# Performance work log

Measured on AMD Instinct MI355X. Metric: run time of the kernel, lower is better.

Reference implementation:

```python
import math
import jax, jax.numpy as jnp
from jax import lax
import numpy as np

D_MODEL = 1024
BATCH = 4
SEQ = 4096
DEPTH = 1
DEC_BATCH = 32
DEC_SEQ = 4
PAST_LEN = 8192
PAGE_SIZE = 128

HEAD_DIM = 64
NSA_HEADS = 8
NSA_KV_HEADS = 2
NSA_GROUP = NSA_HEADS // NSA_KV_HEADS
CMP_LEN = 32
CMP_STRIDE = 16
CMP_RATIO = CMP_LEN // CMP_STRIDE
CMP_HIDDEN = 64
SLC_BLOCK = 64
SLC_RATIO = SLC_BLOCK // CMP_STRIDE
N_SELECT = 16
WINDOW = 512
Q_BLOCK = 128
N_KV_SLOTS = 6
GLA_HEADS = 4
GLA_DK = 64
GLA_DV = 128
GLA_LOWRANK = 16
GLA_NORMALIZER = 16.0
GLA_CHUNK = 32
N_BUCKETS = 32
MAX_DISTANCE = 128
D_FF = ((8 * D_MODEL + 767) // 768) * 256
D_PLE = 256
EPS = 1e-6
NEG_INF = -1e30
FORCED_SCORE = 1e9

NSA_Q_DIM = NSA_HEADS * HEAD_DIM
NSA_KV_DIM = N_KV_SLOTS * NSA_KV_HEADS * HEAD_DIM
NSA_GATE_DIM = 3 * NSA_HEADS
GLA_QK_DIM = GLA_HEADS * GLA_DK
GLA_V_DIM = GLA_HEADS * GLA_DV
MIX_WIDTH = NSA_Q_DIM + GLA_V_DIM
IN_SPLITS = (NSA_Q_DIM, NSA_KV_DIM, NSA_GATE_DIM, GLA_QK_DIM, GLA_QK_DIM, GLA_V_DIM, GLA_LOWRANK, GLA_V_DIM)
IN_DIM = sum(IN_SPLITS)


def rmsnorm(x, g):
    xf = x.astype(jnp.float32)
    xf = xf * lax.rsqrt(jnp.mean(xf * xf, axis=-1, keepdims=True) + EPS)
    return xf.astype(x.dtype) * g


def t5_bucket(dist):
    n = jnp.maximum(dist, 0)
    max_exact = N_BUCKETS // 2
    nf = jnp.maximum(n, 1).astype(jnp.float32)
    large = max_exact + (jnp.log(nf / max_exact) / math.log(MAX_DISTANCE / max_exact)
                         * (N_BUCKETS - max_exact)).astype(jnp.int32)
    large = jnp.minimum(large, N_BUCKETS - 1)
    return jnp.where(n < max_exact, n, large)


def split_projection(xn, w_in):
    B, T, _ = xn.shape
    offs = np.cumsum(IN_SPLITS)[:-1].tolist()
    q_n, kv, gt, q_g, k_g, v_g, lr, g_g = jnp.split(xn @ w_in, offs, axis=-1)
    q_n = q_n.reshape(B, T, NSA_KV_HEADS, NSA_GROUP, HEAD_DIM)
    kv = kv.reshape(B, T, N_KV_SLOTS, NSA_KV_HEADS, HEAD_DIM)
    gt = jax.nn.sigmoid(gt).reshape(B, T, 3, NSA_KV_HEADS, NSA_GROUP, 1)
    q_g = q_g.reshape(B, T, GLA_HEADS, GLA_DK) * (GLA_DK ** -0.5)
    k_g = k_g.reshape(B, T, GLA_HEADS, GLA_DK)
    v_g = v_g.reshape(B, T, GLA_HEADS, GLA_DV)
    g_g = g_g.reshape(B, T, GLA_HEADS, GLA_DV)
    return q_n, kv, gt, q_g, k_g, v_g, lr, g_g


def compress_rows(rows, pe, w1, w2):
    B, T, G, HD = rows.shape
    nb = T // CMP_STRIDE
    sub = rows[:, :nb * CMP_STRIDE].reshape(B, nb, CMP_STRIDE, G, HD)
    pe_r = pe.reshape(CMP_RATIO, CMP_STRIDE, HD)
    w1_r = w1.reshape(CMP_RATIO, CMP_STRIDE, HD, CMP_HIDDEN)
    n_cmp = nb - CMP_RATIO + 1
    h = sum(jnp.einsum('bnsgd,sdh->bngh', sub[:, j:j + n_cmp] + pe_r[j][:, None, :], w1_r[j])
            for j in range(CMP_RATIO))
    return jnp.einsum('bngh,hd->bngd', jax.nn.gelu(h), w2)


def nsa_query_block(q, pos, k_cmp, v_cmp, k_slc, v_slc, rel_bias):
    B, Q, G, R, _ = q.shape
    scale = HEAD_DIM ** -0.5
    n_cmp = k_cmp.shape[1]
    n_slc = k_slc.shape[2]
    blk_end = jnp.arange(n_cmp, dtype=jnp.int32) * CMP_STRIDE + (CMP_LEN - 1)
    dist_c = pos[:, None] - blk_end[None, :]
    vis_c = (dist_c >= 0)[None, :, :, None, None]
    bias_c = rel_bias[t5_bucket(dist_c)].reshape(Q, n_cmp, G, R)
    s_c = jnp.einsum('bqgrd,bngd->bqngr', q, k_cmp).astype(jnp.float32) * scale + bias_c
    p_c = jax.nn.softmax(jnp.where(vis_c, s_c, NEG_INF), axis=2) * vis_c
    o_cmp = jnp.einsum('bqngr,bngd->bqgrd', p_c.astype(v_cmp.dtype), v_cmp)
    imp = jnp.swapaxes(p_c.sum(-1), 2, 3)
    lead = CMP_RATIO - 1
    total = SLC_RATIO * n_slc + lead
    imp = jnp.pad(imp, ((0, 0), (0, 0), (0, 0), (lead, total - lead - n_cmp)))
    span = SLC_RATIO * (n_slc - 1) + 1
    imp_slc = sum(imp[..., m - n + lead: m - n + lead + span: SLC_RATIO]
                  for m in range(SLC_RATIO) for n in range(CMP_RATIO))
    blk = jnp.arange(n_slc, dtype=jnp.int32)[None, :]
    cur = (pos // SLC_BLOCK)[:, None]
    vis_s = blk * SLC_BLOCK <= pos[:, None]
    forced = (blk == 0) | (blk == cur) | (blk == cur - 1)
    score = jnp.where(forced[None, :, None], FORCED_SCORE,
                      jnp.where(vis_s[None, :, None], imp_slc, -1.0))
    n_sel = min(N_SELECT, n_slc)
    _, idx = lax.top_k(score, n_sel)
    b_idx = jnp.arange(B)[:, None, None, None]
    g_idx = jnp.arange(G)[None, None, :, None]
    n_keys = n_sel * SLC_BLOCK
    ks = k_slc[b_idx, g_idx, idx].reshape(B, Q, G, n_keys, HEAD_DIM)
    vs = v_slc[b_idx, g_idx, idx].reshape(B, Q, G, n_keys, HEAD_DIM)
    key_pos = (idx[..., None] * SLC_BLOCK + jnp.arange(SLC_BLOCK, dtype=jnp.int32)).reshape(B, Q, G, n_keys)
    dist_s = pos[None, :, None, None] - key_pos
    table_g = rel_bias.reshape(N_BUCKETS, G, R).transpose(1, 0, 2)
    bias_s = table_g[g_idx, t5_bucket(dist_s)]
    s_s = jnp.einsum('bqgrd,bqgkd->bqgkr', q, ks).astype(jnp.float32) * scale + bias_s
    p_s = jax.nn.softmax(jnp.where((dist_s >= 0)[..., None], s_s, NEG_INF), axis=3)
    o_slc = jnp.einsum('bqgkr,bqgkd->bqgrd', p_s.astype(vs.dtype), vs)
    return o_cmp, o_slc


def nsa_global(q, pos, rows, cmp_pe, cmp_w1, cmp_w2, rel_bias, q_block):
    B, T = rows.shape[:2]
    k_cmp = compress_rows(rows[:, :, 0], cmp_pe[0], cmp_w1[0], cmp_w2[0])
    v_cmp = compress_rows(rows[:, :, 1], cmp_pe[1], cmp_w1[1], cmp_w2[1])
    n_slc = -(-T // SLC_BLOCK)
    slc = jnp.pad(rows[:, :, 2:4], ((0, 0), (0, n_slc * SLC_BLOCK - T), (0, 0), (0, 0), (0, 0)))
    slc = slc.reshape(B, n_slc, SLC_BLOCK, 2, NSA_KV_HEADS, HEAD_DIM).transpose(3, 0, 4, 1, 2, 5)
    Q = q.shape[1]
    nqb = Q // q_block
    qb = jnp.swapaxes(q.reshape(B, nqb, q_block, NSA_KV_HEADS, NSA_GROUP, HEAD_DIM), 0, 1)
    pb = pos.reshape(nqb, q_block)
    o_cmp, o_slc = lax.map(
        lambda a: nsa_query_block(a[0], a[1], k_cmp, v_cmp, slc[0], slc[1], rel_bias), (qb, pb))
    o_cmp = jnp.swapaxes(o_cmp, 0, 1).reshape(B, Q, NSA_KV_HEADS, NSA_GROUP, HEAD_DIM)
    o_slc = jnp.swapaxes(o_slc, 0, 1).reshape(B, Q, NSA_KV_HEADS, NSA_GROUP, HEAD_DIM)
    return o_cmp, o_slc


def window_attend(q, k, v, q_pos, k_pos, rel_bias):
    B, N, Q, G, R, _ = q.shape
    K = k.shape[2]
    dist = q_pos[:, :, None] - k_pos[:, None, :]
    valid = ((dist >= 0) & (dist < WINDOW) & (k_pos[:, None, :] >= 0))[None, :, :, :, None, None]
    bias = rel_bias[t5_bucket(dist)].reshape(N, Q, K, G, R)
    s = jnp.einsum('bnqgrd,bnkgd->bnqkgr', q, k).astype(jnp.float32) * (HEAD_DIM ** -0.5) + bias
    p = jax.nn.softmax(jnp.where(valid, s, NEG_INF), axis=3)
    return jnp.einsum('bnqkgr,bnkgd->bnqgrd', p.astype(v.dtype), v)


def gla_chunked(q, k, v, log_a, s0):
    B, T, H, _ = q.shape
    DV = v.shape[-1]
    C = min(GLA_CHUNK, T)
    nc = -(-T // C)
    pad = nc * C - T

    def blocks(a):
        a = jnp.pad(a.astype(jnp.float32), ((0, 0), (0, pad), (0, 0), (0, 0)))
        return jnp.swapaxes(a.reshape(B, nc, C, H, a.shape[-1]), 0, 1)

    causal = jnp.tril(jnp.ones((C, C), dtype=bool))

    def step(S, blk):
        qc, kc, vc, ac = blk
        b = jnp.cumsum(ac, axis=1)
        qe = qc * jnp.exp(b)
        ke = kc * jnp.exp(-b)
        att = jnp.where(causal, jnp.einsum('bihd,bjhd->bhij', qe, ke), 0.0)
        o = jnp.einsum('bhij,bjhv->bihv', att, vc) + jnp.einsum('bihd,bhdv->bihv', qe, S)
        b_last = b[:, -1]
        kd = kc * jnp.exp(b_last[:, None] - b)
        S = S * jnp.exp(b_last)[..., None] + jnp.einsum('bjhd,bjhv->bhdv', kd, vc)
        return S, o

    S, o = lax.scan(step, s0.astype(jnp.float32), (blocks(q), blocks(k), blocks(v), blocks(log_a)))
    o = jnp.swapaxes(o, 0, 1).reshape(B, nc * C, H, DV)[:, :T]
    return o, S


def gla_branch(q_g, k_g, v_g, lr, w_gk, b_gk, s0):
    B, T = q_g.shape[:2]
    log_a = jax.nn.log_sigmoid((lr @ w_gk + b_gk).astype(jnp.float32)) / GLA_NORMALIZER
    o, S = gla_chunked(q_g, k_g, v_g, log_a.reshape(B, T, GLA_HEADS, GLA_DK), s0)
    return o.astype(q_g.dtype), S


def mixer_output(o_cmp, o_slc, o_win, gates, o_gla, g_gla, gla_norm, w_o):
    B, T = o_cmp.shape[:2]
    o_nsa = (gates[:, :, 0] * o_cmp + gates[:, :, 1] * o_slc + gates[:, :, 2] * o_win).reshape(B, T, NSA_Q_DIM)
    o_g = (rmsnorm(o_gla, gla_norm) * jax.nn.silu(g_gla)).reshape(B, T, GLA_V_DIM)
    return jnp.concatenate([o_nsa, o_g], axis=-1) @ w_o


def mix_prompt(xn, w_in, cmp_pe, cmp_w1, cmp_w2, w_gk, b_gk, gla_norm, w_o, rel_bias):
    B, T, _ = xn.shape
    q_n, kv, gates, q_g, k_g, v_g, lr, g_g = split_projection(xn, w_in)
    pos = jnp.arange(T, dtype=jnp.int32)
    o_cmp, o_slc = nsa_global(q_n, pos, kv[:, :, :4], cmp_pe, cmp_w1, cmp_w2, rel_bias, min(Q_BLOCK, T))
    nb = T // Q_BLOCK
    nwb = WINDOW // Q_BLOCK
    wk = jnp.pad(kv[:, :, 4:], ((0, 0), (nwb * Q_BLOCK, 0), (0, 0), (0, 0), (0, 0)))
    wk = wk.reshape(B, nb + nwb, Q_BLOCK, 2, NSA_KV_HEADS, HEAD_DIM)
    band = jnp.concatenate([wk[:, j:j + nb] for j in range(nwb + 1)], axis=2)
    k_pos = (jnp.arange(nb, dtype=jnp.int32)[:, None] - nwb) * Q_BLOCK + jnp.arange((nwb + 1) * Q_BLOCK, dtype=jnp.int32)[None, :]
    o_win = window_attend(q_n.reshape(B, nb, Q_BLOCK, NSA_KV_HEADS, NSA_GROUP, HEAD_DIM),
                          band[:, :, :, 0], band[:, :, :, 1], pos.reshape(nb, Q_BLOCK), k_pos, rel_bias)
    o_win = o_win.reshape(B, T, NSA_KV_HEADS, NSA_GROUP, HEAD_DIM)
    s0 = jnp.zeros((B, GLA_HEADS, GLA_DK, GLA_DV), jnp.float32)
    o_gla, s_new = gla_branch(q_g, k_g, v_g, lr, w_gk, b_gk, s0)
    out = mixer_output(o_cmp, o_slc, o_win, gates, o_gla, g_g, gla_norm, w_o)
# ... rest of the reference not shown
```

## Files before the change

kernel.hip:

```cpp
#include <hip/hip_runtime.h>
#include <cstdio>
#include <cstdint>

constexpr int DM = 1024, TP = 16384, TS = 128, MTOT = TP + TS, MPAD = 16640, SEQ = 4096, NBATCH = 4, DBATCH = 32, DSEQ = 4, PAST = 8192;
constexpr int NPROJ = 3072, DFF = 2816, DPLE = 256, NGU = 2 * DFF;
constexpr int C_QN = 0, C_KV = 512, C_WIN = 1024, C_GT = 1280, C_QG = 1304, C_KG = 1560, C_VG = 1816, C_LR = 2328, C_GG = 2344, NIN = 2856;
constexpr float EPS = 1e-6f;
constexpr size_t O_Y = 0, O_KV = (size_t)MTOT * 1024, O_WINP = O_KV + (size_t)MTOT * 512, O_WINS = O_WINP + 4 * 512 * 256,
                 O_GLAP = O_WINS + (size_t)32 * 512 * 256, O_GLAS = O_GLAP + 4 * 4 * 64 * 128, O_END = O_GLAS + (size_t)32 * 4 * 64 * 128;
namespace pg8 {
#define PG8_LAS __attribute__((address_space(3)))
typedef unsigned short bf16_t;
typedef short bf16x8 __attribute__((ext_vector_type(8)));
typedef float f32x4 __attribute__((ext_vector_type(4)));
typedef unsigned u32x4 __attribute__((ext_vector_type(4)));
constexpr int BM = 256, BK = 64, HALF = 128, HTB = HALF * BK * 2  , STAGE_BYTES = 8 * HTB, NXCD = 8, WGM = 8;

__host__ __device__ __forceinline__ int lds_byte(int r, int c) { const int st = (r >> 4) * 2 + (c >> 5), rr = r & 15, cc = c & 31, ob = rr * 64 + cc * 2; return st * 1024 + (ob ^ (((ob >> 9) & 1) << 5)); }
__host__ __device__ __forceinline__ void stage_rc(int b, int& R, int& C) { const int st = b / 1024, sb = b % 1024, swz = sb ^ (((sb >> 9) & 1) << 5); R = (st >> 1) * 16 + swz / 64; C = (st & 1) * 32 + (swz % 64) / 2; }
__host__ __device__ __forceinline__ int perm32(int rho) { const int n = rho >> 4, i = rho & 15; return 8 * (i >> 2) + 4 * n + (i & 3); }

struct Unit { int pm, pn; };
struct Gemm { const bf16_t* A; const bf16_t* Bt; int M, N, K; };

// ... 430 lines not shown
        o8[64 * j] = (unsigned long long)pk2(v[j].x * rstd * gg.x, v[j].y * rstd * gg.y) | ((unsigned long long)pk2(v[j].z * rstd * gg.z, v[j].w * rstd * gg.w) << 32); }
}
__device__ __forceinline__ void p0_prologue(const Frame& F, const Args& A) {
    unsigned char* ws = A.ws;
    LAS float* scr = (LAS float*)(F.lds + F.wave * 16384);
    const int gw = F.vcu * NWAVES + F.wave, NGW = F.G * NWAVES, lane = F.lane;
    constexpr int I_IN = 16 * 96, I_O = 16 * 32, I_G = 16 * 88, I_D = 44 * 32, I_PG = 16 * 32, I_PL = 4 * 32, I_C1 = 128  , I_C2 = 2 * 1 * 2;
    constexpr int NITEMS = I_IN + I_O + 2 * I_G + I_D + I_PG + I_PL + I_C1 + I_C2;
    for (int it = gw; it < NITEMS; it += NGW) {
        int r = it;
        if (r < I_IN) { p0_tr_item(A.in[9], NIN, 1024, NIN, 96, (bf16*)(ws + WS_WIN), 0, nullptr, scr, r, lane); continue; } r -= I_IN;
        if (r < I_O) { p0_tr_item(A.in[16], 1024, 1024, 1024, 32, (bf16*)(ws + WS_WO), 0, nullptr, scr, r, lane); continue; } r -= I_O;
        if (r < I_G) { p0_tr_item(A.in[18], DFF, 1024, DFF, 88, (bf16*)(ws + WS_WGU), 1, A.in[17], scr, r, lane); continue; } r -= I_G;
        if (r < I_G) { p0_tr_item(A.in[19], DFF, 1024, DFF, 88, (bf16*)(ws + WS_WGU), 2, A.in[17], scr, r, lane); continue; } r -= I_G;
        if (r < I_D) { p0_tr_item(A.in[20], 1024, DFF, 1024, 32, (bf16*)(ws + WS_WDN), 0, nullptr, scr, r, lane); continue; } r -= I_D;
        if (r < I_PG) { p0_tr_item(A.in[23], 1024, 1024, 1024, 32, (bf16*)(ws + WS_WPG), 0, A.in[22], scr, r, lane); continue; } r -= I_PG;
        if (r < I_PL) { p0_tr_item(A.in[21], 1024, 256, 1024, 32, (bf16*)(ws + WS_WPLE), 0, nullptr, scr, r, lane); continue; } r -= I_PL;
        if (r < I_C1) {
#pragma unroll
            for (int q4 = 0; q4 < 4; ++q4) { const int ch = (r * 4 + q4) * 64 + lane; const int l = ch & 63, ks = (ch >> 6) & 63, ht = (ch >> 12) & 1, jj = (ch >> 13) & 1, slot = ch >> 14;
                const float* src = A.in[11] + ((size_t)slot * 2048 + jj * 1024 + 16 * ks + 8 * (l >> 5)) * 64 + 32 * ht + (l & 31);
                v4u o; o.x = pk2(src[0], src[64]); o.y = pk2(src[128], src[192]); o.z = pk2(src[256], src[320]); o.w = pk2(src[384], src[448]);
                *(GAS v4u*)((bf16*)(ws + WS_WC1) + (size_t)ch * 8) = o; }
            continue; } r -= I_C1;
        { const int slot = r / 2; p0_tr_item(A.in[12] + (size_t)slot * 64 * 64, 64, 64, 64, 2, (bf16*)(ws + WS_WC2) + (size_t)slot * 64 * 64, 0, nullptr, scr, r % 2, lane); }
    }
    if (F.vcu < 2) { const int slot = F.vcu; const float* pe = A.in[10] + slot * 2048 + F.wave * 256; const float* w1 = A.in[11] + (size_t)slot * 2048 * 64 + (size_t)F.wave * 256 * 64; float a = 0.f;
#pragma unroll 16
        for (int k = 0; k < 256; ++k) a += pe[k] * w1[k * 64 + lane];
        ((LAS float*)(F.lds + F.wave * 16384 + 12288))[lane] = a; __syncthreads();
        if (F.wave == 0) { float t = 0.f;
#pragma unroll
            for (int w = 0; w < 8; ++w) t += ((LAS float*)(F.lds + w * 16384 + 12288))[lane];
            ((float*)(ws + WS_C1))[slot * 64 + lane] = t; }
    }
    bf16* XN = (bf16*)(ws + WS_XN);
    for (int m0 = gw; m0 < MPAD; m0 += 2 * NGW) {
        f32x4 v[2][4];
#pragma unroll
        for (int q = 0; q < 2; ++q) { const int m = m0 + q * NGW; if (m < MTOT) { const GAS f32x4* xr = (const GAS f32x4*)((m < TP) ? A.in[0] + (size_t)m * DM : A.in[1] + (size_t)(m - TP) * DM) + lane;
#pragma unroll
            for (int j = 0; j < 4; ++j) v[q][j] = xr[64 * j]; } else {
#pragma unroll
            for (int j = 0; j < 4; ++j) v[q][j] = (f32x4){0.f, 0.f, 0.f, 0.f}; } }
#pragma unroll
        for (int q = 0; q < 2; ++q) { const int m = m0 + q * NGW; if (m < MPAD) {
            float s = 0.f;
#pragma unroll
            for (int j = 0; j < 4; ++j) s += (v[q][j].x * v[q][j].x + v[q][j].y * v[q][j].y) + (v[q][j].z * v[q][j].z + v[q][j].w * v[q][j].w);
            const float rstd = 1.0f / sqrtf(wave_sum(s) * (1.f / DM) + EPS);
            GAS unsigned long long* o8 = (GAS unsigned long long*)(XN + (size_t)m * DM) + lane; const GAS f32x4* gr = (const GAS f32x4*)A.in[8] + lane;
#pragma unroll
            for (int j = 0; j < 4; ++j) { const f32x4 gg = gr[64 * j];
                o8[64 * j] = (unsigned long long)pk2(v[q][j].x * rstd * gg.x, v[q][j].y * rstd * gg.y) | ((unsigned long long)pk2(v[q][j].z * rstd * gg.z, v[q][j].w * rstd * gg.w) << 32); } } }
    }
    bf16* PP = (bf16*)(ws + WS_PPLE);
    for (int m0 = gw; m0 < MPAD; m0 += 4 * NGW) {
        f32x4 v[4];
#pragma unroll
        for (int q = 0; q < 4; ++q) { const int m = m0 + q * NGW; v[q] = (f32x4){0.f, 0.f, 0.f, 0.f}; if (m < MTOT) v[q] = ((const GAS f32x4*)((m < TP) ? A.in[6] + (size_t)m * DPLE : A.in[7] + (size_t)(m - TP) * DPLE))[lane]; }
#pragma unroll
        for (int q = 0; q < 4; ++q) { const int m = m0 + q * NGW; if (m < MPAD) { v2u o; o.x = pk2(v[q].x, v[q].y); o.y = pk2(v[q].z, v[q].w); ((GAS v2u*)(PP + (size_t)m * DPLE))[lane] = o;
            if (m >= MTOT) { GAS v4u* z = (GAS v4u*)((bf16*)(ws + WS_MIX) + (size_t)m * DM) + lane; z[0] = (v4u){0, 0, 0, 0}; z[64] = (v4u){0, 0, 0, 0}; } } }
    }
    for (int it0 = gw; it0 < DBATCH * 508; it0 += 4 * NGW) {
        f32x4 v[4];
#pragma unroll
        for (int q = 0; q < 4; ++q) { const int it = it0 + q * NGW; if (it < DBATCH * 508) { const int b = it / 508, r = it % 508; v[q] = ((const GAS f32x4*)(A.in[3] + (size_t)(b * 512 + r + 4) * 256))[lane]; } }
#pragma unroll
        for (int q = 0; q < 4; ++q) { const int it = it0 + q * NGW; if (it < DBATCH * 508) { const int b = it / 508, r = it % 508; ((GAS f32x4*)(A.out + O_WINS + (size_t)(b * 512 + r) * 256))[lane] = v[q]; } }
    }
}

constexpr float LOG2E = 1.4426950408889634f;
typedef short v4i16_t __attribute__((ext_vector_type(4)));
__device__ __forceinline__ s16x4 vtr(LAS const unsigned char* p) { return __builtin_bit_cast(s16x4, __builtin_amdgcn_ds_read_tr16_b64_v4i16((LAS v4i16_t*)p)); }
__device__ __forceinline__ unsigned cvtpk(float lo, float hi) { typedef float f2 __attribute__((ext_vector_type(2))); typedef __bf16 b2 __attribute__((ext_vector_type(2))); f2 v = {lo, hi}; b2 b = __builtin_convertvector(v, b2); return __builtin_bit_cast(unsigned, b); }
__device__ __forceinline__ int t5_bucket(int n) {
    if (n < 16) return n;
    const int large = 16 + (int)(logf((float)n / 16.0f) / 2.0794415416798357f * 16.0f);
    return large < 31 ? large : 31;
}
constexpr int HI_BASE = 131072 + 512, AT_LUT = HI_BASE, HI_IMPA = AT_LUT + 4096, HI_IMPB = HI_IMPA + 2176, HI_SEL = HI_IMPB + 2176, HI_SCS = HI_SEL + 128, HI_TL = HI_SCS + 512, HI_XCH = HI_TL + 512, HI_Q = HI_XCH + 8192, HI_END = HI_Q + 64;
constexpr int AT_K0 = 0, AT_V0 = 16384, AT_IMPA = 36864, AT_IMPB = AT_IMPA + 64 * 65 * 4 + 64, AT_SEL = AT_IMPB + 64 * 65 * 4 + 64, AT_MISC = AT_SEL + 1024, AT_QF = ((AT_MISC + 4096 + 1023) / 1024) * 1024, AT_END = AT_QF + 32768;
struct AttnLane {
    int koff;
    int kx;
    int voff0, voff1;
    int r32, h;
};
__device__ __forceinline__ AttnLane attn_lane(int lane) {
    AttnLane L; L.r32 = lane & 31; L.h = lane >> 5; L.koff = L.r32 * 128; L.kx = (L.r32 >> 1) & 7;
    const int i16 = lane & 15, q = i16 >> 2, p = i16 & 3, g1 = (lane >> 4) & 1;
    const int base = (4 * L.h + q) * 128 + g1 * 32 + (p >> 1) * 16 + (p & 1) * 8;
    L.voff0 = base + ((q >> 1) * 64); L.voff1 = base + (((q >> 1) ^ 1) * 64);
    return L;
}
__device__ __forceinline__ void attn_fill_lut(LAS float* lut, const float* rel_bias, int tid) {
    for (int e = tid; e < 1024; e += NWAVES * 64) { const int dist = e >> 3, hd = e & 7; lut[e] = rel_bias[t5_bucket(dist) * 8 + hd] * LOG2E; }
}
__device__ __forceinline__ void attn_commit(LAS unsigned char* kb, LAS unsigned char* vb, int tid, v4u k, v4u v) {
    const int row = tid >> 3, ch = tid & 7;
    *(LAS v4u*)(kb + row * 128 + ((ch ^ ((row >> 1) & 7)) << 4)) = k;
    *(LAS v4u*)(vb + row * 128 + ((ch ^ (((row >> 1) & 1) << 2)) << 4)) = v;
}
__device__ __forceinline__ f32x16 attn_qk(LAS const unsigned char* kb, int hf, const AttnLane& L, const bf16x8 (&qf)[4]) {
    f32x16 s = {};
#pragma unroll
    for (int ks = 0; ks < 4; ++ks) { const bf16x8 kf = *(LAS const bf16x8*)(kb + hf * 4096 + L.koff + (((2 * ks + L.h) ^ L.kx) << 4)); s = __builtin_amdgcn_mfma_f32_32x32x16_bf16(kf, qf[ks], s, 0, 0, 0); }
    return s;
}
__device__ __forceinline__ void attn_pv(LAS const unsigned char* vb, int hf, const AttnLane& L, const f32x16& p, f32x16 (&o)[2]) {
#pragma unroll
    for (int s = 0; s < 2; ++s) {
        v4u pw; pw.x = cvtpk(p[8 * s + 0], p[8 * s + 1]); pw.y = cvtpk(p[8 * s + 2], p[8 * s + 3]); pw.z = cvtpk(p[8 * s + 4], p[8 * s + 5]); pw.w = cvtpk(p[8 * s + 6], p[8 * s + 7]);
        const bf16x8 pb = __builtin_bit_cast(bf16x8, pw);
        const int rb = (32 * hf + 16 * s) * 128;
        { const s16x4 lo = vtr(vb + rb + L.voff0), hi = vtr(vb + rb + 1024 + L.voff0); const bf16x8 vf = {lo[0], lo[1], lo[2], lo[3], hi[0], hi[1], hi[2], hi[3]};
          o[0] = __builtin_amdgcn_mfma_f32_32x32x16_bf16(vf, pb, o[0], 0, 0, 0); }
        { const s16x4 lo = vtr(vb + rb + L.voff1), hi = vtr(vb + rb + 1024 + L.voff1); const bf16x8 vf = {lo[0], lo[1], lo[2], lo[3], hi[0], hi[1], hi[2], hi[3]};
          o[1] = __builtin_amdgcn_mfma_f32_32x32x16_bf16(vf, pb, o[1], 0, 0, 0); }
    }
}
__device__ __forceinline__ float max16(const f32x16& a) {
    float m0 = fmaxf(fmaxf(a[0], a[1]), fmaxf(a[2], a[3])), m1 = fmaxf(fmaxf(a[4], a[5]), fmaxf(a[6], a[7])), m2 = fmaxf(fmaxf(a[8], a[9]), fmaxf(a[10], a[11])), m3 = fmaxf(fmaxf(a[12], a[13]), fmaxf(a[14], a[15]));
    return fmaxf(fmaxf(m0, m1), fmaxf(m2, m3));
}
__device__ __forceinline__ float sum16(const f32x16& a) {
    return ((a[0] + a[1]) + (a[2] + a[3])) + ((a[4] + a[5]) + (a[6] + a[7])) + (((a[8] + a[9]) + (a[10] + a[11])) + ((a[12] + a[13]) + (a[14] + a[15])));
}
__device__ __forceinline__ float xmax32(float v) { const auto rr = __builtin_amdgcn_permlane32_swap(__float_as_uint(v), __float_as_uint(v), false, false); return fmaxf(__uint_as_float(rr[0]), __uint_as_float(rr[1])); }
__device__ __forceinline__ float xsum32(float v) { const auto rr = __builtin_amdgcn_permlane32_swap(__float_as_uint(v), __float_as_uint(v), false, false); return __uint_as_float(rr[0]) + __uint_as_float(rr[1]); }
__device__ __forceinline__ void attn_softmax_pv(LAS const unsigned char* vb, const AttnLane& L, f32x16& t0, f32x16& t1, float& m, float& lh, f32x16 (&o)[2]) {
    const float tm = xmax32(fmaxf(max16(t0), max16(t1)));
    if (__any(tm > m + 8.0f)) {
        const float mn = fmaxf(m, tm), mu0 = (mn == -INFINITY) ? 0.f : mn;
        const float alpha = __builtin_amdgcn_exp2f(m - mu0);
#pragma unroll
        for (int r = 0; r < 16; ++r) { o[0][r] *= alpha; o[1][r] *= alpha; }
        lh *= alpha; m = mn;
    }
    const float mu = (m == -INFINITY) ? 0.f : m;
#pragma unroll
    for (int r = 0; r < 16; ++r) { t0[r] = __builtin_amdgcn_exp2f(t0[r] - mu); t1[r] = __builtin_amdgcn_exp2f(t1[r] - mu); }
    lh += sum16(t0) + sum16(t1);
    attn_pv(vb, 0, L, t0, o); attn_pv(vb, 1, L, t1, o);
}
#define KEYIDX(hf, reg, h) (32 * (hf) + ((reg) & 3) + 8 * ((reg) >> 2) + 4 * (h))
__device__ __forceinline__ void score_far(f32x16& t0, f32x16& t1, float cb) {
#pragma unroll
    for (int r = 0; r < 16; ++r) { t0[r] = fmaf(t0[r], LOG2E, cb); t1[r] = fmaf(t1[r], LOG2E, cb); }
}
__device__ __forceinline__ void score_near1(f32x16& t, int hf, int h, LAS const float* lut, int hd, int dbase, int dstep, int dmax, int klim, bool colok) {
#pragma unroll
    for (int r = 0; r < 16; ++r) {
        const int ki = KEYIDX(hf, r, h); const int dist = dbase - dstep * ki; const int di = dist < 0 ? 0 : (dist > 127 ? 127 : dist); const float bv = lut[di * 8 + hd];
        const bool ok = colok && dist >= 0 && dist < dmax && ki < klim; const float v = fmaf(t[r], LOG2E, bv); t[r] = ok ? v : -INFINITY; }
}
__device__ __forceinline__ void score_near(f32x16& t0, f32x16& t1, int h, LAS const float* lut, int hd, int dbase, int dstep, int dmax, int klim, bool colok) {
    score_near1(t0, 0, h, lut, hd, dbase, dstep, dmax, klim, colok);
    __builtin_amdgcn_sched_barrier(0);
    score_near1(t1, 1, h, lut, hd, dbase, dstep, dmax, klim, colok);
    __builtin_amdgcn_sched_barrier(0);
}

__device__ __forceinline__ void win_unit(const Frame& F, const Args& A, LAS unsigned char* sh, int b, int g, int qb) {
    const bf16* PROJ = (const bf16*)(A.ws + WS_PROJ);
    const int lane = hw_lane(), w = F.wave, tid = w * 64 + lane;
    const AttnLane L = attn_lane(lane);
    const int tq = 64 * qb + 8 * w + (L.r32 >> 2), hd = g * 4 + (L.r32 & 3);
    const size_t tokq = (size_t)b * SEQ + tq;
    bf16x8 qf[4];
#pragma unroll
    for (int ks = 0; ks < 4; ++ks) qf[ks] = *(const bf16x8*)(PROJ + tokq * NPROJ + C_QN + hd * 64 + 16 * ks + 8 * L.h);
    LAS const float* lut = (LAS const float*)(sh + AT_LUT);
    const float bfar = lut[127 * 8 + hd];
    const int kt0 = qb >= 8 ? qb - 8 : 0, nt = qb - kt0 + 1;
    const int srow = tid >> 3, sch = tid & 7;
    const bf16* ksrc = PROJ + ((size_t)b * SEQ + srow) * NPROJ + C_WIN + g * 64 + sch * 8;
    v4u kr, vr;
    kr = *(const v4u*)(ksrc + (size_t)(64 * kt0) * NPROJ); vr = *(const v4u*)(ksrc + (size_t)(64 * kt0) * NPROJ + 128);
    __syncthreads();
    attn_commit(sh + AT_K0, sh + AT_V0, tid, kr, vr);
    __syncthreads();
    float m = -INFINITY, l = 0.f; f32x16 o[2]; o[0] = f32x16{}; o[1] = f32x16{};
    for (int it = 0; it < nt; ++it) {
        const int kt = kt0 + it, buf = it & 1;
        if (it + 1 < nt) { kr = *(const v4u*)(ksrc + (size_t)(64 * (kt + 1)) * NPROJ); vr = *(const v4u*)(ksrc + (size_t)(64 * (kt + 1)) * NPROJ + 128); }
        LAS const unsigned char* kb = sh + AT_K0 + buf * 8192; LAS const unsigned char* vb = sh + AT_V0 + buf * 8192;
        f32x16 t0 = attn_qk(kb, 0, L, qf), t1 = attn_qk(kb, 1, L, qf);
        if (kt <= qb - 3 && kt >= qb - 7) score_far(t0, t1, bfar);
        else score_near(t0, t1, L.h, lut, hd, tq - 64 * kt, 1, 512, 64, true);
        attn_softmax_pv(vb, L, t0, t1, m, l, o);
        if (it + 1 < nt) attn_commit(sh + AT_K0 + (buf ^ 1) * 8192, sh + AT_V0 + (buf ^ 1) * 8192, tid, kr, vr);
        __syncthreads();
    }
    const float rl = __builtin_amdgcn_rcpf(xsum32(l));
    bf16* dst = (bf16*)(A.ws + WS_OWIN) + tokq * 512 + hd * 64;
#pragma unroll
    for (int dt = 0; dt < 2; ++dt)
#pragma unroll
        for (int rq = 0; rq < 4; ++rq) { v2u wv; wv.x = cvtpk(o[dt][4 * rq] * rl, o[dt][4 * rq + 1] * rl); wv.y = cvtpk(o[dt][4 * rq + 2] * rl, o[dt][4 * rq + 3] * rl);
            *(v2u*)(dst + 32 * dt + 8 * rq + 4 * L.h) = wv; }
}

__device__ __forceinline__ void nsa_unit(const Frame& F, const Args& A, LAS unsigned char* sh, int b, int g, int qb) {
    const bf16* PROJ = (const bf16*)(A.ws + WS_PROJ);
    const int lane = hw_lane(), w = F.wave, tid = w * 64 + lane;
    const AttnLane L = attn_lane(lane);
    const int qloc = 8 * w + (L.r32 >> 2);
    const int tq = 64 * qb + qloc, hd = g * 4 + (L.r32 & 3);
    const size_t tokq = (size_t)b * SEQ + tq;
    LAS bf16x8* qlds = (LAS bf16x8*)(sh + AT_QF) + tid;
    __syncthreads();
#pragma unroll
    for (int ks = 0; ks < 4; ++ks) qlds[ks * 512] = *(const bf16x8*)(PROJ + tokq * NPROJ + C_QN + hd * 64 + 16 * ks + 8 * L.h);
#define NSA_LOADQ() bf16x8 qf[4]; _Pragma("unroll") for (int ks = 0; ks < 4; ++ks) qf[ks] = qlds[ks * 512]
    LAS const float* lut = (LAS const float*)(sh + AT_LUT);
    const float bfar = lut[127 * 8 + hd];
    LAS float* impA = (LAS float*)(sh + AT_IMPA); LAS float* impB = (LAS float*)(sh + AT_IMPB);
    LAS unsigned long long* selm = (LAS unsigned long long*)(sh + AT_SEL);
    const int srow = tid >> 3, sch = tid & 7;
    v4u kr, vr;
    const int nct = (4 * qb + 3 + 63) >> 6;
    const bf16* kcs = (const bf16*)(A.ws + WS_KCP) + ((size_t)(b * 256 + srow) * 2 + g) * 64 + sch * 8;
    const bf16* vcs = (const bf16*)(A.ws + WS_VCP) + ((size_t)(b * 256 + srow) * 2 + g) * 64 + sch * 8;
    __syncthreads();
    for (int e = tid; e < 64 * 65; e += NWAVES * 64) { impA[e] = 0.f; impB[e] = 0.f; }
    float mc = -INFINITY, lc = 0.f;
#pragma unroll 1
    for (int pass = 0; pass < 2; ++pass) {
        kr = *(const v4u*)(kcs); vr = *(const v4u*)(vcs);
        __syncthreads();
        attn_commit(sh + AT_K0, sh + AT_V0, tid, kr, vr);
        __syncthreads();
        const float mu = (mc == -INFINITY) ? 0.f : mc, il = lc > 0.f ? __builtin_amdgcn_rcpf(lc) : 0.f;
#pragma unroll 1
        for (int ct = 0; ct < nct; ++ct) {
            const int buf = ct & 1;
            if (ct + 1 < nct) { kr = *(const v4u*)(kcs + (size_t)(64 * (ct + 1)) * 128); vr = *(const v4u*)(vcs + (size_t)(64 * (ct + 1)) * 128); }
            LAS const unsigned char* kb = sh + AT_K0 + buf * 8192; LAS const unsigned char* vb = sh + AT_V0 + buf * 8192;
            NSA_LOADQ();
            f32x16 t0 = attn_qk(kb, 0, L, qf), t1 = attn_qk(kb, 1, L, qf);
            score_near(t0, t1, L.h, lut, hd, tq - 31 - 1024 * ct, 16, 1 << 30, 255 - 64 * ct, true);
            if (pass == 0) {
                const float tm = xmax32(fmaxf(max16(t0), max16(t1)));
                const float mn = fmaxf(mc, tm), mu0 = (mn == -INFINITY) ? 0.f : mn;
                const float alpha = __builtin_amdgcn_exp2f(mc - mu0);
                float ps = 0.f;
#pragma unroll
                for (int r = 0; r < 16; ++r) ps += __builtin_amdgcn_exp2f(t0[r] - mu0) + __builtin_amdgcn_exp2f(t1[r] - mu0);
                ps = xsum32(ps);
                lc = lc * alpha + ps; mc = mn;
            } else {
#pragma unroll
                for (int r = 0; r < 16; ++r) { t0[r] = __builtin_amdgcn_exp2f(t0[r] - mu) * il; t1[r] = __builtin_amdgcn_exp2f(t1[r] - mu) * il; }
#pragma unroll
                for (int hf = 0; hf < 2; ++hf) {
                    float x[16];
#pragma unroll
                    for (int r = 0; r < 16; ++r) { float v = hf ? t1[r] : t0[r]; v += __shfl_xor(v, 1); v += __shfl_xor(v, 2); x[r] = v; }
                    if ((L.r32 & 3) == 0) {
#pragma unroll
                        for (int rq = 0; rq < 4; ++rq) { const int jq = 16 * ct + 8 * hf + 2 * rq + L.h;
                            impA[qloc * 65 + jq] = 2.0f * (x[4 * rq] + x[4 * rq + 1] + x[4 * rq + 2]) + x[4 * rq + 3];
                            impB[qloc * 65 + jq + 1] = x[4 * rq + 3]; }
                    }
                }
            }
            if (ct + 1 < nct) attn_commit(sh + AT_K0 + (buf ^ 1) * 8192, sh + AT_V0 + (buf ^ 1) * 8192, tid, kr, vr);
            __syncthreads();
        }
    }
#pragma unroll 1
    for (int qi = 0; qi < 8; ++qi) {
        const int q = 8 * w + qi;
        unsigned long long mk;
        if (qb < 16) mk = (2ull << qb) - 1ull;
        else {
            const bool forced = (lane == 0) || (lane == qb) || (lane == qb - 1);
            const float sc = forced ? 1e9f : (lane <= qb ? impA[q * 65 + lane] + impB[q * 65 + lane] : -1.0f);
            int rank = 0;
#pragma unroll 8
            for (int jj = 0; jj < 64; ++jj) { const float ov = __uint_as_float(__builtin_amdgcn_readlane(__float_as_uint(sc), jj)); rank += ((ov > sc) || (ov == sc && jj < lane)) ? 1 : 0; }
            mk = __ballot(rank < 16 && lane <= qb);
        }
        if (lane == 0) selm[q] = mk;
    }
    __syncthreads();
    const unsigned long long mysel = selm[qloc];
    unsigned long long um = 0ull;
#pragma unroll 8
    for (int q_ = 0; q_ < 64; ++q_) um |= selm[q_];
    um = ((unsigned long long)__builtin_amdgcn_readfirstlane((unsigned)(um >> 32)) << 32) | (unsigned long long)__builtin_amdgcn_readfirstlane((unsigned)um);
    const bf16* ksrc = PROJ + ((size_t)b * SEQ + srow) * NPROJ + C_KV + 2 * 128 + g * 64 + sch * 8;
    float m = -INFINITY, l = 0.f; f32x16 o[2]; o[0] = f32x16{}; o[1] = f32x16{};
    int j = __builtin_ctzll(um); um &= um - 1;
    kr = *(const v4u*)(ksrc + (size_t)(64 * j) * NPROJ); vr = *(const v4u*)(ksrc + (size_t)(64 * j) * NPROJ + 128);
    attn_commit(sh + AT_K0, sh + AT_V0, tid, kr, vr);
    __syncthreads();
    int buf = 0;
#pragma unroll 1
    for (;;) {
        const int jn = um ? __builtin_ctzll(um) : -1; um &= um - 1;
        if (jn >= 0) { kr = *(const v4u*)(ksrc + (size_t)(64 * jn) * NPROJ); vr = *(const v4u*)(ksrc + (size_t)(64 * jn) * NPROJ + 128); }
        LAS const unsigned char* kb = sh + AT_K0 + buf * 8192; LAS const unsigned char* vb = sh + AT_V0 + buf * 8192;
        const bool selj = (mysel >> j) & 1ull;
        if (__any(selj)) {
            NSA_LOADQ();
            f32x16 t0 = attn_qk(kb, 0, L, qf), t1 = attn_qk(kb, 1, L, qf);
            if (j <= qb - 3) score_far(t0, t1, selj ? bfar : -INFINITY);
            else score_near(t0, t1, L.h, lut, hd, tq - 64 * j, 1, 1 << 30, 64, selj);
            attn_softmax_pv(vb, L, t0, t1, m, l, o);
        }
        if (jn >= 0) attn_commit(sh + AT_K0 + (buf ^ 1) * 8192, sh + AT_V0 + (buf ^ 1) * 8192, tid, kr, vr);
        __syncthreads();
        if (jn < 0) break;
        j = jn; buf ^= 1;
    }
    const bf16* gp = PROJ + tokq * NPROJ + C_GT + hd;
    const float g0 = __builtin_amdgcn_rcpf(1.0f + __expf(-bf2f(gp[0]))), g1 = __builtin_amdgcn_rcpf(1.0f + __expf(-bf2f(gp[8]))), g2 = __builtin_amdgcn_rcpf(1.0f + __expf(-bf2f(gp[16])));
    const float rl = g1 * __builtin_amdgcn_rcpf(xsum32(l));
    const bf16* ow = (const bf16*)(A.ws + WS_OWIN) + tokq * 512 + hd * 64;
#pragma unroll
    for (int dt = 0; dt < 2; ++dt)
#pragma unroll
        for (int rq = 0; rq < 4; ++rq) { const int d0 = 32 * dt + 8 * rq + 4 * L.h; const v2u wv = *(const v2u*)(ow + d0);
            o[dt][4 * rq] = rl * o[dt][4 * rq] + g2 * bflo(wv.x); o[dt][4 * rq + 1] = rl * o[dt][4 * rq + 1] + g2 * bfhi(wv.x);
            o[dt][4 * rq + 2] = rl * o[dt][4 * rq + 2] + g2 * bflo(wv.y); o[dt][4 * rq + 3] = rl * o[dt][4 * rq + 3] + g2 * bfhi(wv.y); }
    {
        const float mu = (mc == -INFINITY) ? 0.f : mc, il = lc > 0.f ? g0 * __builtin_amdgcn_rcpf(lc) : 0.f;
        kr = *(const v4u*)(kcs); vr = *(const v4u*)(vcs);
        attn_commit(sh + AT_K0, sh + AT_V0, tid, kr, vr);
        __syncthreads();
#pragma unroll 1
        for (int ct = 0; ct < nct; ++ct) {
            const int cbuf = ct & 1;
            if (ct + 1 < nct) { kr = *(const v4u*)(kcs + (size_t)(64 * (ct + 1)) * 128); vr = *(const v4u*)(vcs + (size_t)(64 * (ct + 1)) * 128); }
            LAS const unsigned char* kb = sh + AT_K0 + cbuf * 8192; LAS const unsigned char* vb = sh + AT_V0 + cbuf * 8192;
            NSA_LOADQ();
            f32x16 t0 = attn_qk(kb, 0, L, qf), t1 = attn_qk(kb, 1, L, qf);
            score_near(t0, t1, L.h, lut, hd, tq - 31 - 1024 * ct, 16, 1 << 30, 255 - 64 * ct, true);
#pragma unroll
            for (int r = 0; r < 16; ++r) { t0[r] = __builtin_amdgcn_exp2f(t0[r] - mu) * il; t1[r] = __builtin_amdgcn_exp2f(t1[r] - mu) * il; }
            attn_pv(vb, 0, L, t0, o); attn_pv(vb, 1, L, t1, o);
            if (ct + 1 < nct) attn_commit(sh + AT_K0 + (cbuf ^ 1) * 8192, sh + AT_V0 + (cbuf ^ 1) * 8192, tid, kr, vr);
            __syncthreads();
        }
    }
    bf16* dst = (bf16*)(A.ws + WS_MIX) + tokq * 1024 + hd * 64;
#pragma unroll
    for (int dt = 0; dt < 2; ++dt)
#pragma unroll
        for (int rq = 0; rq < 4; ++rq) { v2u ov; ov.x = cvtpk(o[dt][4 * rq], o[dt][4 * rq + 1]); ov.y = cvtpk(o[dt][4 * rq + 2], o[dt][4 * rq + 3]); *(v2u*)(dst + 32 * dt + 8 * rq + 4 * L.h) = ov; }
}
#undef NSA_LOADQ

__device__ __forceinline__ v4u pack_f32x8(const float* p) { const f32x4 a = *(const f32x4*)p, b = *(const f32x4*)(p + 4); v4u w; w.x = pk2(a.x, a.y); w.y = pk2(a.z, a.w); w.z = pk2(b.x, b.y); w.w = pk2(b.z, b.w); return w; }
__device__ __forceinline__ void samp_load(const Args& A, int mode, int tile, int b, int g, int srow, int sch, v4u& kr, v4u& vr) {
    const bf16* PROJ = (const bf16*)(A.ws + WS_PROJ);
    kr = (v4u){0, 0, 0, 0}; vr = (v4u){0, 0, 0, 0};
    if (mode == 0) {
        const size_t off = ((size_t)(b * 512 + 64 * tile + srow) * 2 + g) * 64 + sch * 8;
        kr = *(const v4u*)((const bf16*)(A.ws + WS_KCS) + off); vr = *(const v4u*)((const bf16*)(A.ws + WS_VCS) + off);
    } else if (mode == 1) {
        if (tile < 128) { const int page = ((const int*)A.in[5])[b * 64 + (tile >> 1)]; const int row = (tile & 1) * 64 + srow;
            const float* p = A.in[2] + ((size_t)(page * 128 + row) * 4 + 2) * 128 + g * 64 + sch * 8; kr = pack_f32x8(p); vr = pack_f32x8(p + 128); }
        else if (srow < 4) { const bf16* p = PROJ + (size_t)(TP + b * 4 + srow) * NPROJ + C_KV + 2 * 128 + g * 64 + sch * 8; kr = *(const v4u*)p; vr = *(const v4u*)(p + 128); }
    } else {
        const int idx = 64 * tile + srow;
        if (idx < 512) { const float* p = A.in[3] + ((size_t)(b * 512 + idx) * 2) * 128 + g * 64 + sch * 8; kr = pack_f32x8(p); vr = pack_f32x8(p + 128); }
        else if (idx < 516) { const bf16* p = PROJ + (size_t)(TP + b * 4 + idx - 512) * NPROJ + C_WIN + g * 64 + sch * 8; kr = *(const v4u*)p; vr = *(const v4u*)(p + 128); }
    }
}
__device__ __forceinline__ void samp_stage_tile(const Args& A, int mode, int tile, int b, int g, int lane, LAS unsigned char* kb, LAS unsigned char* vb) {
#pragma unroll 1
    for (int i0 = 0; i0 < 8; i0 += 2) {
        v4u kr[2], vr[2];
#pragma unroll
        for (int i = 0; i < 2; ++i) samp_load(A, mode, tile, b, g, (lane >> 3) + 8 * (i0 + i), lane & 7, kr[i], vr[i]);
#pragma unroll
        for (int i = 0; i < 2; ++i) { const int row = (lane >> 3) + 8 * (i0 + i), ch = lane & 7;
            *(LAS v4u*)(kb + row * 128 + ((ch ^ ((row >> 1) & 7)) << 4)) = kr[i];
            *(LAS v4u*)(vb + row * 128 + ((ch ^ (((row >> 1) & 1) << 2)) << 4)) = vr[i]; }
    }
}
__device__ __forceinline__ void samp_unit(const Frame& F, const Args& A, LAS unsigned char* sh, int b, int g) {
    const bf16* PROJ = (const bf16*)(A.ws + WS_PROJ);
    const int lane = hw_lane(), w = F.wave, tid = w * 64 + lane;
    const AttnLane L = attn_lane(lane);
    const bool colok = L.r32 < 16;
    const int qi = (L.r32 >> 2) & 3, hd = g * 4 + (L.r32 & 3);
    const int pos = PAST + qi;
    const size_t tokq = (size_t)TP + b * 4 + qi;
    LAS unsigned char* kb = sh + w * 16384; LAS unsigned char* vb = kb + 8192;
    LAS float* lut = (LAS float*)(sh + AT_LUT);
    LAS float* impA = (LAS float*)(sh + HI_IMPA); LAS float* impB = (LAS float*)(sh + HI_IMPB);
    LAS unsigned long long* selm = (LAS unsigned long long*)(sh + HI_SEL);
    LAS float* scs = (LAS float*)(sh + HI_SCS);
    LAS int* tlist = (LAS int*)(sh + HI_TL);
    LAS float* xch = (LAS float*)(sh + HI_XCH);
    bf16x8 qf[4];
// ... 624 lines not shown
```

Before: 1.181 ms.

## Process two key tiles per barrier stage in window and selected attention

The sliding-window and selected-block attention loops now stage two 64-key K/V tiles per LDS buffer and run a merged online-softmax update over both. This halves the number of __syncthreads and online-softmax rescale checks per key processed. The LDS layout is widened so each stage holds both tiles, which raises LDS use and register pressure. An odd final tile is handled by loading a duplicate and masking it out. The NSA query fragments are now kept in registers instead of being re-read from LDS on every iteration.

```diff
diff --git a/kernel.hip b/kernel.hip
--- a/kernel.hip
+++ b/kernel.hip
@@ -536,7 +536,7 @@
     return large < 31 ? large : 31;
 }
 constexpr int HI_BASE = 131072 + 512, AT_LUT = HI_BASE, HI_IMPA = AT_LUT + 4096, HI_IMPB = HI_IMPA + 2176, HI_SEL = HI_IMPB + 2176, HI_SCS = HI_SEL + 128, HI_TL = HI_SCS + 512, HI_XCH = HI_TL + 512, HI_Q = HI_XCH + 8192, HI_END = HI_Q + 64;
-constexpr int AT_K0 = 0, AT_V0 = 16384, AT_IMPA = 36864, AT_IMPB = AT_IMPA + 64 * 65 * 4 + 64, AT_SEL = AT_IMPB + 64 * 65 * 4 + 64, AT_MISC = AT_SEL + 1024, AT_QF = ((AT_MISC + 4096 + 1023) / 1024) * 1024, AT_END = AT_QF + 32768;
+constexpr int AT_K0 = 0, AT_V0 = 16384, AT_ST = 32768  , AT_IMPA = 65536, AT_IMPB = AT_IMPA + 64 * 65 * 4 + 64, AT_SEL = AT_IMPB + 64 * 65 * 4 + 64, AT_MISC = AT_SEL + 1024, AT_QF = ((AT_MISC + 4096 + 1023) / 1024) * 1024, AT_END = AT_QF + 32768;
 struct AttnLane {
     int koff;
     int kx;
@@ -600,6 +600,24 @@
     lh += sum16(t0) + sum16(t1);
     attn_pv(vb, 0, L, t0, o); attn_pv(vb, 1, L, t1, o);
 }
+__device__ __forceinline__ void attn_softmax_pv2(LAS const unsigned char* vbA, LAS const unsigned char* vbB, const AttnLane& L, f32x16& a0, f32x16& a1, f32x16& b0, f32x16& b1, float& m, float& lh, f32x16 (&o)[2]) {
+    const float tm = xmax32(fmaxf(fmaxf(max16(a0), max16(a1)), fmaxf(max16(b0), max16(b1))));
+    if (__any(tm > m + 8.0f)) {
+        const float mn = fmaxf(m, tm), mu0 = (mn == -INFINITY) ? 0.f : mn;
+        const float alpha = __builtin_amdgcn_exp2f(m - mu0);
+#pragma unroll
+        for (int r = 0; r < 16; ++r) { o[0][r] *= alpha; o[1][r] *= alpha; }
+        lh *= alpha; m = mn;
+    }
+    const float mu = (m == -INFINITY) ? 0.f : m;
+#pragma unroll
+    for (int r = 0; r < 16; ++r) { a0[r] = __builtin_amdgcn_exp2f(a0[r] - mu); a1[r] = __builtin_amdgcn_exp2f(a1[r] - mu); }
+    attn_pv(vbA, 0, L, a0, o); attn_pv(vbA, 1, L, a1, o);
+#pragma unroll
+    for (int r = 0; r < 16; ++r) { b0[r] = __builtin_amdgcn_exp2f(b0[r] - mu); b1[r] = __builtin_amdgcn_exp2f(b1[r] - mu); }
+    lh += (sum16(a0) + sum16(a1)) + (sum16(b0) + sum16(b1));
+    attn_pv(vbB, 0, L, b0, o); attn_pv(vbB, 1, L, b1, o);
+}
 #define KEYIDX(hf, reg, h) (32 * (hf) + ((reg) & 3) + 8 * ((reg) >> 2) + 4 * (h))
 __device__ __forceinline__ void score_far(f32x16& t0, f32x16& t1, float cb) {
 #pragma unroll
@@ -629,26 +647,34 @@
     for (int ks = 0; ks < 4; ++ks) qf[ks] = *(const bf16x8*)(PROJ + tokq * NPROJ + C_QN + hd * 64 + 16 * ks + 8 * L.h);
     LAS const float* lut = (LAS const float*)(sh + AT_LUT);
     const float bfar = lut[127 * 8 + hd];
-    const int kt0 = qb >= 8 ? qb - 8 : 0, nt = qb - kt0 + 1;
+    const int kt0 = qb >= 8 ? qb - 8 : 0, nt = qb - kt0 + 1, nst = (nt + 1) >> 1;
     const int srow = tid >> 3, sch = tid & 7;
     const bf16* ksrc = PROJ + ((size_t)b * SEQ + srow) * NPROJ + C_WIN + g * 64 + sch * 8;
-    v4u kr, vr;
-    kr = *(const v4u*)(ksrc + (size_t)(64 * kt0) * NPROJ); vr = *(const v4u*)(ksrc + (size_t)(64 * kt0) * NPROJ + 128);
-    __syncthreads();
-    attn_commit(sh + AT_K0, sh + AT_V0, tid, kr, vr);
+    v4u kra, vra, krb, vrb;
+#define WIN_LOAD(st) do { const int ka_ = kt0 + 2 * (st), kb_ = (ka_ + 1 <= qb) ? ka_ + 1 : ka_; \
+        kra = *(const v4u*)(ksrc + (size_t)(64 * ka_) * NPROJ); vra = *(const v4u*)(ksrc + (size_t)(64 * ka_) * NPROJ + 128); \
+        krb = *(const v4u*)(ksrc + (size_t)(64 * kb_) * NPROJ); vrb = *(const v4u*)(ksrc + (size_t)(64 * kb_) * NPROJ + 128); } while (0)
+#define WIN_COMMIT(buf) do { attn_commit(sh + (buf) * AT_ST, sh + (buf) * AT_ST + 8192, tid, kra, vra); attn_commit(sh + (buf) * AT_ST + 16384, sh + (buf) * AT_ST + 24576, tid, krb, vrb); } while (0)
+    WIN_LOAD(0);
+    __syncthreads();
+    WIN_COMMIT(0);
     __syncthreads();
     float m = -INFINITY, l = 0.f; f32x16 o[2]; o[0] = f32x16{}; o[1] = f32x16{};
-    for (int it = 0; it < nt; ++it) {
-        const int kt = kt0 + it, buf = it & 1;
-        if (it + 1 < nt) { kr = *(const v4u*)(ksrc + (size_t)(64 * (kt + 1)) * NPROJ); vr = *(const v4u*)(ksrc + (size_t)(64 * (kt + 1)) * NPROJ + 128); }
-        LAS const unsigned char* kb = sh + AT_K0 + buf * 8192; LAS const unsigned char* vb = sh + AT_V0 + buf * 8192;
-        f32x16 t0 = attn_qk(kb, 0, L, qf), t1 = attn_qk(kb, 1, L, qf);
-        if (kt <= qb - 3 && kt >= qb - 7) score_far(t0, t1, bfar);
-        else score_near(t0, t1, L.h, lut, hd, tq - 64 * kt, 1, 512, 64, true);
-        attn_softmax_pv(vb, L, t0, t1, m, l, o);
-        if (it + 1 < nt) attn_commit(sh + AT_K0 + (buf ^ 1) * 8192, sh + AT_V0 + (buf ^ 1) * 8192, tid, kr, vr);
-        __syncthreads();
-    }
+#pragma unroll 1
+    for (int st = 0; st < nst; ++st) {
+        const int buf = st & 1, ka = kt0 + 2 * st, kb2 = ka + 1;
+        if (st + 1 < nst) WIN_LOAD(st + 1);
+        LAS const unsigned char* sb = sh + buf * AT_ST;
+        f32x16 a0 = attn_qk(sb, 0, L, qf), a1 = attn_qk(sb, 1, L, qf), b0 = attn_qk(sb + 16384, 0, L, qf), b1 = attn_qk(sb + 16384, 1, L, qf);
+        if (ka <= qb - 3 && ka >= qb - 7) score_far(a0, a1, bfar); else score_near(a0, a1, L.h, lut, hd, tq - 64 * ka, 1, 512, 64, true);
+        if (kb2 > qb) score_far(b0, b1, -INFINITY);
+        else if (kb2 <= qb - 3 && kb2 >= qb - 7) score_far(b0, b1, bfar); else score_near(b0, b1, L.h, lut, hd, tq - 64 * kb2, 1, 512, 64, true);
+        attn_softmax_pv2(sb + 8192, sb + 24576, L, a0, a1, b0, b1, m, l, o);
+        if (st + 1 < nst) WIN_COMMIT(buf ^ 1);
+        __syncthreads();
+    }
+#undef WIN_LOAD
+#undef WIN_COMMIT
     const float rl = __builtin_amdgcn_rcpf(xsum32(l));
     bf16* dst = (bf16*)(A.ws + WS_OWIN) + tokq * 512 + hd * 64;
 #pragma unroll
@@ -665,11 +691,10 @@
     const int qloc = 8 * w + (L.r32 >> 2);
     const int tq = 64 * qb + qloc, hd = g * 4 + (L.r32 & 3);
     const size_t tokq = (size_t)b * SEQ + tq;
-    LAS bf16x8* qlds = (LAS bf16x8*)(sh + AT_QF) + tid;
-    __syncthreads();
-#pragma unroll
-    for (int ks = 0; ks < 4; ++ks) qlds[ks * 512] = *(const bf16x8*)(PROJ + tokq * NPROJ + C_QN + hd * 64 + 16 * ks + 8 * L.h);
-#define NSA_LOADQ() bf16x8 qf[4]; _Pragma("unroll") for (int ks = 0; ks < 4; ++ks) qf[ks] = qlds[ks * 512]
+    bf16x8 qf[4];
+#pragma unroll
+    for (int ks = 0; ks < 4; ++ks) qf[ks] = *(const bf16x8*)(PROJ + tokq * NPROJ + C_QN + hd * 64 + 16 * ks + 8 * L.h);
+#define NSA_LOADQ() do {} while (0)
     LAS const float* lut = (LAS const float*)(sh + AT_LUT);
     const float bfar = lut[127 * 8 + hd];
     LAS float* impA = (LAS float*)(sh + AT_IMPA); LAS float* impB = (LAS float*)(sh + AT_IMPB);
@@ -749,29 +774,38 @@
     um = ((unsigned long long)__builtin_amdgcn_readfirstlane((unsigned)(um >> 32)) << 32) | (unsigned long long)__builtin_amdgcn_readfirstlane((unsigned)um);
     const bf16* ksrc = PROJ + ((size_t)b * SEQ + srow) * NPROJ + C_KV + 2 * 128 + g * 64 + sch * 8;
     float m = -INFINITY, l = 0.f; f32x16 o[2]; o[0] = f32x16{}; o[1] = f32x16{};
-    int j = __builtin_ctzll(um); um &= um - 1;
-    kr = *(const v4u*)(ksrc + (size_t)(64 * j) * NPROJ); vr = *(const v4u*)(ksrc + (size_t)(64 * j) * NPROJ + 128);
-    attn_commit(sh + AT_K0, sh + AT_V0, tid, kr, vr);
+    v4u krb, vrb;
+    int ja, jb;
+#define SLC_NEXT(JA, JB) do { JA = um ? __builtin_ctzll(um) : -1; um &= um - 1; JB = um ? __builtin_ctzll(um) : -1; um &= um - 1; } while (0)
+#define SLC_LOAD(JA, JB) do { const int jb_ = (JB) >= 0 ? (JB) : (JA); \
+        kr = *(const v4u*)(ksrc + (size_t)(64 * (JA)) * NPROJ); vr = *(const v4u*)(ksrc + (size_t)(64 * (JA)) * NPROJ + 128); \
+        krb = *(const v4u*)(ksrc + (size_t)(64 * jb_) * NPROJ); vrb = *(const v4u*)(ksrc + (size_t)(64 * jb_) * NPROJ + 128); } while (0)
+#define SLC_COMMIT(buf) do { attn_commit(sh + (buf) * AT_ST, sh + (buf) * AT_ST + 8192, tid, kr, vr); attn_commit(sh + (buf) * AT_ST + 16384, sh + (buf) * AT_ST + 24576, tid, krb, vrb); } while (0)
+    SLC_NEXT(ja, jb);
+    SLC_LOAD(ja, jb);
+    SLC_COMMIT(0);
     __syncthreads();
     int buf = 0;
 #pragma unroll 1
     for (;;) {
-        const int jn = um ? __builtin_ctzll(um) : -1; um &= um - 1;
-        if (jn >= 0) { kr = *(const v4u*)(ksrc + (size_t)(64 * jn) * NPROJ); vr = *(const v4u*)(ksrc + (size_t)(64 * jn) * NPROJ + 128); }
-        LAS const unsigned char* kb = sh + AT_K0 + buf * 8192; LAS const unsigned char* vb = sh + AT_V0 + buf * 8192;
-        const bool selj = (mysel >> j) & 1ull;
-        if (__any(selj)) {
-            NSA_LOADQ();
-            f32x16 t0 = attn_qk(kb, 0, L, qf), t1 = attn_qk(kb, 1, L, qf);
-            if (j <= qb - 3) score_far(t0, t1, selj ? bfar : -INFINITY);
-            else score_near(t0, t1, L.h, lut, hd, tq - 64 * j, 1, 1 << 30, 64, selj);
-            attn_softmax_pv(vb, L, t0, t1, m, l, o);
+        int na, nb; SLC_NEXT(na, nb);
+        if (na >= 0) SLC_LOAD(na, nb);
+        LAS const unsigned char* sb = sh + buf * AT_ST;
+        const bool sela = (mysel >> ja) & 1ull, selb = jb >= 0 && ((mysel >> jb) & 1ull);
+        if (__any(sela || selb)) {
+            f32x16 a0 = attn_qk(sb, 0, L, qf), a1 = attn_qk(sb, 1, L, qf), b0 = attn_qk(sb + 16384, 0, L, qf), b1 = attn_qk(sb + 16384, 1, L, qf);
+            if (ja <= qb - 3) score_far(a0, a1, sela ? bfar : -INFINITY); else score_near(a0, a1, L.h, lut, hd, tq - 64 * ja, 1, 1 << 30, 64, sela);
+            if (jb <= qb - 3) score_far(b0, b1, selb ? bfar : -INFINITY); else score_near(b0, b1, L.h, lut, hd, tq - 64 * jb, 1, 1 << 30, 64, selb);
+            attn_softmax_pv2(sb + 8192, sb + 24576, L, a0, a1, b0, b1, m, l, o);
         }
-        if (jn >= 0) attn_commit(sh + AT_K0 + (buf ^ 1) * 8192, sh + AT_V0 + (buf ^ 1) * 8192, tid, kr, vr);
-        __syncthreads();
-        if (jn < 0) break;
-        j = jn; buf ^= 1;
-    }
+        if (na >= 0) SLC_COMMIT(buf ^ 1);
+        __syncthreads();
+        if (na < 0) break;
+        ja = na; jb = nb; buf ^= 1;
+    }
+#undef SLC_NEXT
+#undef SLC_LOAD
+#undef SLC_COMMIT
     const bf16* gp = PROJ + tokq * NPROJ + C_GT + hd;
     const float g0 = __builtin_amdgcn_rcpf(1.0f + __expf(-bf2f(gp[0]))), g1 = __builtin_amdgcn_rcpf(1.0f + __expf(-bf2f(gp[8]))), g2 = __builtin_amdgcn_rcpf(1.0f + __expf(-bf2f(gp[16])));
     const float rl = g1 * __builtin_amdgcn_rcpf(xsum32(l));
```

New measurement: 1.170 ms. Within noise of the previous version (-0.9%).
